# Optimization experiments

Hardware: AMD Instinct MI355X
Metric: run time of the kernel (lower is better)

Reference implementation:

```python
import jax, jax.numpy as jnp
from jax import lax
import numpy as np

D_MODEL = 1024
BATCH = 8
SEQ = 8192
DEPTH = 2

CTX_LEN = 256
GRID_W = 64
HEAD_DIM = 64
ROPE_THETA = 10000.0
NORM_EPS = 1e-6
A_HEADS = 8
A_KV_HEADS = 2
B_HEADS = 8
B_KV_HEADS = 2
WINDOW = 128
BLOCK = 128
AB_Q_COLS = (A_HEADS + B_HEADS) * HEAD_DIM
AB_KV_COLS = 2 * (A_KV_HEADS + B_KV_HEADS) * HEAD_DIM
AB_IN = AB_Q_COLS + AB_KV_COLS
AB_OUT = (A_HEADS + B_HEADS) * HEAD_DIM
C_HEADS = 12
C_WIDTH = C_HEADS * HEAD_DIM
DECAY_LORA = 64
ICLR_LORA = 64
GATE_LORA = 128
LNX_EPS = 64e-5
C_SPLITS = (C_WIDTH, C_WIDTH, C_WIDTH, DECAY_LORA, DECAY_LORA, ICLR_LORA, ICLR_LORA, GATE_LORA)
C_IN = sum(C_SPLITS)
D_GROUPS = 4
D_GROUP_DIM = 64
D_WIDTH = D_GROUPS * D_GROUP_DIM
POOL_WINDOWS = (2, 4, 8, 16)
CD_IN = C_IN + D_WIDTH
CD_OUT = C_WIDTH + D_WIDTH
FFN_HIDDEN = -(-8 * D_MODEL // (3 * 256)) * 256


def rms_norm(x, gain, eps=NORM_EPS):
    xf = x.astype(jnp.float32)
    y = xf * lax.rsqrt(jnp.mean(xf * xf, axis=-1, keepdims=True) + eps)
    return (y * gain.astype(jnp.float32)).astype(x.dtype)


def modulate(h, shift, scale):
    return h * (1.0 + scale) + shift


def swiglu(h, w_in, w_out):
    gate, up = jnp.split(h @ w_in, 2, axis=-1)
    return (jax.nn.silu(gate) * up) @ w_out


def axial_rope_tables(n):
    rows = n // GRID_W
    row = jnp.repeat(jnp.arange(rows, dtype=jnp.float32), GRID_W)
    col = jnp.tile(jnp.arange(GRID_W, dtype=jnp.float32), rows)
    n_freq = HEAD_DIM // 4
    inv = ROPE_THETA ** (-jnp.arange(n_freq, dtype=jnp.float32) / n_freq)
    ang = jnp.concatenate([row[:, None] * inv[None, :], col[:, None] * inv[None, :]], axis=-1)
    return jnp.cos(ang), jnp.sin(ang)


def apply_rope(x, cos, sin):
    half = x.shape[-1] // 2
    xf = x.astype(jnp.float32)
    x1, x2 = xf[..., :half], xf[..., half:]
    c = cos[None, :, None, :]
    s = sin[None, :, None, :]
    return jnp.concatenate([x1 * c - x2 * s, x2 * c + x1 * s], axis=-1).astype(x.dtype)


def _heads(z, h):
    return z.reshape(z.shape[0], z.shape[1], h, HEAD_DIM)


def gqa_attend(q, k, v, mask=None, sink=None):
    b, m, hq, d = q.shape
    hkv = k.shape[2]
    g = hq // hkv
    qg = q.reshape(b, m, hkv, g, d)
    s = jnp.einsum("bmkgd,bskd->bkgms", qg, k, preferred_element_type=jnp.float32) * (d ** -0.5)
    if mask is not None:
        s = jnp.where(mask, s, -jnp.inf)
    if sink is not None:
        sk = jnp.broadcast_to(sink.astype(jnp.float32).reshape(1, hkv, g, 1, 1), s.shape[:-1] + (1,))
        s = jnp.concatenate([s, sk], axis=-1)
    p = jax.nn.softmax(s, axis=-1)
    if sink is not None:
        p = p[..., :-1]
    o = jnp.einsum("bkgms,bskd->bmkgd", p.astype(v.dtype), v)
    return o.reshape(b, m, hq * d)


def window_attention(q, k, v, kc, vc, sink):
    b, n, hq, d = q.shape
    n_ctx = kc.shape[1]
    span = BLOCK + 2 * WINDOW
    kp = jnp.pad(k, ((0, 0), (WINDOW, WINDOW), (0, 0), (0, 0)))
    vp = jnp.pad(v, ((0, 0), (WINDOW, WINDOW), (0, 0), (0, 0)))
    r_idx = jnp.arange(BLOCK)
    s_idx = jnp.arange(span)
    ctx_mask = jnp.ones((BLOCK, n_ctx), dtype=bool)

    def one_block(i):
        start = i * BLOCK
        qb = lax.dynamic_slice_in_dim(q, start, BLOCK, axis=1)
        kb = jnp.concatenate([lax.dynamic_slice_in_dim(kp, start, span, axis=1), kc], axis=1)
        vb = jnp.concatenate([lax.dynamic_slice_in_dim(vp, start, span, axis=1), vc], axis=1)
        qpos = start + r_idx
        kpos = start - WINDOW + s_idx
        local = (jnp.abs(qpos[:, None] - kpos[None, :]) <= WINDOW) & ((kpos >= 0) & (kpos < n))[None, :]
        mask = jnp.concatenate([local, ctx_mask], axis=1)
        return gqa_attend(qb, kb, vb, mask=mask, sink=sink)

    out = lax.map(one_block, jnp.arange(n // BLOCK))
    return jnp.moveaxis(out, 0, 1).reshape(b, n, hq * d)


def global_attention(q, k, v, kc, vc):
    b, n, hq, d = q.shape
    kk = jnp.concatenate([k, kc], axis=1)
    vv = jnp.concatenate([v, vc], axis=1)

    def one_block(i):
        qb = lax.dynamic_slice_in_dim(q, i * BLOCK, BLOCK, axis=1)
        return gqa_attend(qb, kk, vv)

    out = lax.map(one_block, jnp.arange(n // BLOCK))
    return jnp.moveaxis(out, 0, 1).reshape(b, n, hq * d)


def _split_q(p):
    aq, bq = jnp.split(p, [A_HEADS * HEAD_DIM], axis=-1)
    return _heads(aq, A_HEADS), _heads(bq, B_HEADS)


def _split_kv(p):
    a = A_KV_HEADS * HEAD_DIM
    bw = B_KV_HEADS * HEAD_DIM
    ak, av, bk, bv = jnp.split(p, [a, 2 * a, 2 * a + bw], axis=-1)
    return _heads(ak, A_KV_HEADS), _heads(av, A_KV_HEADS), _heads(bk, B_KV_HEADS), _heads(bv, B_KV_HEADS)


def mixer_ab(hl, hc, w_in, q_gain, k_gain, sink, w_out, cos, sin, ctx_out):
    pl = hl @ w_in
    aq, bq = _split_q(pl[..., :AB_Q_COLS])
    ak, av, bk, bv = _split_kv(pl[..., AB_Q_COLS:])
    aq = apply_rope(aq, cos, sin)
    ak = apply_rope(ak, cos, sin)
    bq = apply_rope(rms_norm(bq, q_gain), cos, sin)
    bk = apply_rope(rms_norm(bk, k_gain), cos, sin)
    pc = hc @ (w_in if ctx_out else w_in[:, AB_Q_COLS:])
    ak_c, av_c, bk_c, bv_c = _split_kv(pc[..., -AB_KV_COLS:])
    bk_c = rms_norm(bk_c, k_gain)
    ya = window_attention(aq, ak, av, ak_c, av_c, sink)
    yb = global_attention(bq, bk, bv, bk_c, bv_c)
    out_l = jnp.concatenate([ya, yb], axis=-1) @ w_out
    if not ctx_out:
        return out_l, None
    aq_c, bq_c = _split_q(pc[..., :AB_Q_COLS])
    ya_c = gqa_attend(aq_c, ak_c, av_c, sink=sink)
    yb_c = gqa_attend(rms_norm(bq_c, q_gain), bk_c, bv_c)
    out_c = jnp.concatenate([ya_c, yb_c], axis=-1) @ w_out
    return out_l, out_c


def token_shift_centred(u):
    up = jnp.pad(u, ((0, 0), (1, 1), (0, 0)))
    return 0.5 * (up[:, :-2] + up[:, 2:])


def rwkv_prepare(pc, mu, w0, w2, a0, a2, g2, k_k, k_a):
    b, t, _ = pc.shape
    pc = pc.astype(jnp.float32)
    pc = pc + (token_shift_centred(pc) - pc) * mu
    r, k, v, xw_f, xw_b, xa_f, xa_b, xg = jnp.split(pc, np.cumsum(C_SPLITS)[:-1], axis=-1)
    g = jax.nn.sigmoid(xg) @ g2
    kk = _heads(k * k_k, C_HEADS)
    kk = kk / jnp.maximum(jnp.sqrt(jnp.sum(kk * kk, axis=-1, keepdims=True)), 1e-12)
    dirs = []
    for d, (xw, xa) in enumerate(((xw_f, xa_f), (xw_b, xa_b))):
        w_log = -jax.nn.softplus(-(w0[d] + jnp.tanh(xw) @ w2[d])) - 0.5
        a = jax.nn.sigmoid(a0[d] + xa @ a2[d])
        k_d = k * (1.0 + (a - 1.0) * k_a)
        decay = jnp.exp(-jnp.exp(w_log))
        dirs.append((_heads(decay, C_HEADS), _heads(k_d, C_HEADS), kk * _heads(a, C_HEADS)))
    return _heads(r, C_HEADS), _heads(v, C_HEADS), kk, g, dirs


def rwkv7_scan(s0, decay, k, v, kk, bvec, r, reverse):
    xs = (decay, k, v, kk, bvec) + (() if r is None else (r,))
    xs = tuple(jnp.moveaxis(z, 1, 0) for z in xs)

    def step(S, inp):
        w_t, k_t, v_t, kk_t, b_t = inp[:5]
        sa = jnp.einsum("bhvk,bhk->bhv", S, -kk_t)
        S = S * w_t[:, :, None, :] + sa[..., None] * b_t[:, :, None, :] + v_t[..., None] * k_t[:, :, None, :]
        y = None if r is None else jnp.einsum("bhvk,bhk->bhv", S, inp[5])
        return S, y

    s_fin, ys = lax.scan(step, s0, xs, reverse=reverse)
    return s_fin, (None if r is None else jnp.moveaxis(ys, 0, 1))


def rwkv_bidirectional(prep, s0_f, s0_b, with_output):
    r, v, kk, g, dirs = prep
    outs = []
    finals = []
    for (decay, k_d, b_d), s0, rev in zip(dirs, (s0_f, s0_b), (False, True)):
        s_fin, y = rwkv7_scan(s0, decay, k_d, v, kk, b_d, r if with_output else None, rev)
        finals.append(s_fin)
        outs.append(y)
    y = outs[0] + outs[1] if with_output else None
    return y, finals[0], finals[1]


def rwkv_output(y, prep, lnx_w, lnx_b, r_k):
    r, v, kk, g, dirs = prep
    b, t = y.shape[:2]
    mean = jnp.mean(y, axis=-1, keepdims=True)
    var = jnp.mean(jnp.square(y - mean), axis=-1, keepdims=True)
    yn = ((y - mean) * lax.rsqrt(var + LNX_EPS)).reshape(b, t, C_WIDTH) * lnx_w + lnx_b
    bonus = sum(jnp.sum(r * k_d * r_k, axis=-1, keepdims=True) * v for (_, k_d, _) in dirs)
    return (yn + bonus.reshape(b, t, C_WIDTH)) * g


def multiscale_pool(u, pool_w, pool_scale):
    b, t, _ = u.shape
    uf = u.astype(jnp.float32).reshape(b, t, D_GROUPS, D_GROUP_DIM)
    cs = jnp.pad(jnp.cumsum(uf, axis=1), ((0, 0), (1, 0), (0, 0), (0, 0)))
    pos = jnp.arange(t)
    outs = []
    for gi, w in enumerate(POOL_WINDOWS):
        lo = jnp.clip(pos - w // 2, 0, t)
        hi = jnp.clip(pos + (w - 1 - w // 2) + 1, 0, t)
        csg = cs[:, :, gi]
        mean = (csg[:, hi] - csg[:, lo]) / (hi - lo).astype(jnp.float32)[None, :, None]
        outs.append(mean - uf[:, :, gi])
    pooled = jnp.stack(outs, axis=2)
    y = jnp.einsum("btgi,gio->btgo", pooled, pool_w.astype(jnp.float32)).reshape(b, t, D_WIDTH)
    return (y * pool_scale).astype(u.dtype)


def mixer_cd(hl, hc, w_in, mu, w0, w2, a0, a2, g2, k_k, k_a, r_k, lnx_w, lnx_b,
             pool_w, pool_scale, w_out, ctx_out):
    rw = (mu, w0, w2, a0, a2, g2, k_k, k_a)
    b = hl.shape[0]
    pl = hl @ w_in
    pc = hc @ (w_in if ctx_out else w_in[:, :C_IN])
    prep_c = rwkv_prepare(pc[..., :C_IN], *rw)
    zeros = jnp.zeros((b, C_HEADS, HEAD_DIM, HEAD_DIM), jnp.float32)
    yc, s_f, s_b = rwkv_bidirectional(prep_c, zeros, zeros, ctx_out)
    prep_l = rwkv_prepare(pl[..., :C_IN], *rw)
    yl, _, _ = rwkv_bidirectional(prep_l, s_f, s_b, True)
    out_l = jnp.concatenate([rwkv_output(yl, prep_l, lnx_w, lnx_b, r_k).astype(hl.dtype),
                             multiscale_pool(pl[..., C_IN:], pool_w, pool_scale)], axis=-1) @ w_out
    if not ctx_out:
        return out_l, None
    out_c = jnp.concatenate([rwkv_output(yc, prep_c, lnx_w, lnx_b, r_k).astype(hc.dtype),
                             multiscale_pool(pc[..., C_IN:], pool_w, pool_scale)], axis=-1) @ w_out
    return out_l, out_c


def setup_inputs(seed: int = 0) -> dict:
    key = jax.random.key(seed)
    keys = iter(jax.random.split(key, 32))
    f32 = jnp.float32
    n_even = (DEPTH + 1) // 2
# ... rest of the reference not shown
```

## Files before the change

kernel.hip:

```cpp
#include <hip/hip_runtime.h>
#include <hip/hip_cooperative_groups.h>
#include <cstdio>
#include <cstdint>
namespace cg = cooperative_groups;

typedef unsigned short bf16_t;
typedef short bf16x8 __attribute__((ext_vector_type(8)));
typedef float f32x4 __attribute__((ext_vector_type(4)));
typedef float f32x16 __attribute__((ext_vector_type(16)));
typedef float f32x2 __attribute__((ext_vector_type(2)));
typedef unsigned u32x4 __attribute__((ext_vector_type(4)));
typedef unsigned u32x2 __attribute__((ext_vector_type(2)));
#define DI __device__ __forceinline__

constexpr int NLAT = 65536, NCTX = 2048, NTOK = NLAT + NCTX, DM = 1024, SEQ = 8192, CTXL = 256;
constexpr int FFH = 2816, CDIN = 2944, KVLEN = SEQ + CTXL;
constexpr float EPS = 1e-6f, LNX_EPS = 64e-5f;
constexpr float QSCALE = 0.125f * 1.4426950408889634f, LOG2E = 1.4426950408889634f;

constexpr size_t MB = 1u << 20;
constexpr size_t OFF_WAB_IN = 0, OFF_WAB_OUT = 3 * MB, OFF_WCD_IN = 5 * MB, OFF_WCD_OUT = 11 * MB, OFF_WFFN_IN = 13 * MB, OFF_WFFN_OUT = 35 * MB,
                 OFF_WG2 = 46 * MB, OFF_MOD = 47 * MB, OFF_MODP = 48 * MB, OFF_ROPE = 52 * MB, OFF_XLC = 53 * MB, OFF_H = 61 * MB, OFF_BIG = 193 * MB;
constexpr size_t OFF_PL0 = OFF_BIG, OFF_KB = OFF_BIG + 198 * MB, OFF_VT = OFF_BIG + 231 * MB;
constexpr size_t OFF_HID = OFF_BIG;
// ... 88 lines not shown
        const unsigned voA = (unsigned)(lr * lda + lc * 8), voB = (unsigned)(lr * ldb + lc * 8);
        f32x16 acc[2][4];
#pragma unroll
        for (int i = 0; i < 2; ++i)
#pragma unroll
            for (int j = 0; j < 4; ++j)
#pragma unroll
                for (int r = 0; r < 16; ++r) acc[i][j][r] = 0.f;
        u32x4 ra[4], rb[8];
#pragma unroll
        for (int i = 0; i < 4; ++i) ra[i] = *(const u32x4*)((Au + (size_t)(32 * i) * lda) + voA);
#pragma unroll
        for (int i = 0; i < 8; ++i) rb[i] = *(const u32x4*)((Bu + (size_t)(32 * i) * ldb) + voB);
        for (int kt = 0; kt < nk; ++kt) {
#pragma unroll
            for (int i = 0; i < 4; ++i) *(u32x4*)(lds + swz(lr + 32 * i, lc)) = ra[i];
#pragma unroll
            for (int i = 0; i < 8; ++i) *(u32x4*)(lds + 16384 + swz(lr + 32 * i, lc)) = rb[i];
            __syncthreads();
            if (kt + 1 < nk) {
#pragma unroll
                for (int i = 0; i < 4; ++i) ra[i] = *(const u32x4*)((Au + (size_t)(32 * i) * lda + (kt + 1) * 64) + voA);
#pragma unroll
                for (int i = 0; i < 8; ++i) rb[i] = *(const u32x4*)((Bu + (size_t)(32 * i) * ldb + (kt + 1) * 64) + voB);
            }
            __builtin_amdgcn_s_setprio(1);
#pragma unroll 2
            for (int ks = 0; ks < 4; ++ks) {
                bf16x8 af[2], bfr[4];
                const unsigned xo = (c0 ^ (unsigned)(2 * ks)) << 4;
#pragma unroll
                for (int i = 0; i < 2; ++i) af[i] = *(const bf16x8*)(lds + (roA + xo) + i * 4096);
#pragma unroll
                for (int j = 0; j < 4; ++j) bfr[j] = *(const bf16x8*)(lds + (roB + xo) + j * 4096);
#pragma unroll
                for (int i = 0; i < 2; ++i)
#pragma unroll
                    for (int j = 0; j < 4; ++j) acc[i][j] = MFMA32(af[i], bfr[j], acc[i][j]);
            }
            __builtin_amdgcn_s_setprio(0);
            __syncthreads();
        }
        int lane_e = lane; asm volatile("" : "+v"(lane_e));
        epi.template operator()<4>(acc, tm * 128 + wm * 64, tn * 256 + wn * 128, lane_e);
    }
}

DI int cu(int r) { return (r & 3) + 8 * (r >> 2); }
struct EpiStoreBf16 {
    bf16_t* C; int ldc;
    template <int NI> DI void operator()(const f32x16 (&acc)[2][NI], int row0, int col0, int lane) const {
        if (col0 >= ldc) return;
        const unsigned lo = (unsigned)(4 * (lane >> 5) * ldc + (lane & 31));
        bf16_t* base = C + (size_t)row0 * ldc + col0;
#pragma unroll
        for (int mi = 0; mi < 2; ++mi)
#pragma unroll
            for (int ni = 0; ni < NI; ++ni)
#pragma unroll
                for (int r = 0; r < 16; ++r) (base + (size_t)(32 * mi + cu(r)) * ldc + 32 * ni)[lo] = f2bf(acc[mi][ni][r]);
    }
};
struct EpiResidual {
    const float* srcL; const float* srcC; float* dstL; float* dstC; const float* mod; int gate_idx;
    template <int NI> DI void operator()(const f32x16 (&acc)[2][NI], int row0, int col0, int lane) const {
        const bool lat = row0 < NLAT;
        const float* src = (lat ? srcL + (size_t)row0 * DM : srcC + (size_t)(row0 - NLAT) * DM) + col0;
        float* dst = (lat ? dstL + (size_t)row0 * DM : dstC + (size_t)(row0 - NLAT) * DM) + col0;
        const float* g = mod + ((lat ? (row0 >> 13) : 8) * 6 + gate_idx) * 1024 + col0;
        const unsigned l31 = lane & 31, lo = (unsigned)(4 * (lane >> 5) * DM) + l31;
#pragma unroll
        for (int ni = 0; ni < NI; ++ni) {
            const float gv = (g + 32 * ni)[l31];
            float sv[32];
#pragma unroll
            for (int q = 0; q < 32; ++q) sv[q] = (src + (32 * (q >> 4) + cu(q & 15)) * DM + 32 * ni)[lo];
#pragma unroll
            for (int q = 0; q < 32; ++q) (dst + (32 * (q >> 4) + cu(q & 15)) * DM + 32 * ni)[lo] = sv[q] + gv * acc[q >> 4][ni][q & 15];
            asm volatile("" ::: "memory");
        }
    }
};
struct EpiInprojL0 {
    bf16_t* C; const float* qgain; const float* ct; const float* st;
    template <int NI> DI void operator()(const f32x16 (&acc)[2][NI], int row0, int col0, int lane) const {
        const int l31 = lane & 31, lh = lane >> 5;
        const unsigned lo = (unsigned)(4 * lh * 1536 + l31);
        bf16_t* base = C + (size_t)row0 * 1536 + col0;
        if (col0 >= 1024) {
#pragma unroll
            for (int mi = 0; mi < 2; ++mi)
#pragma unroll
                for (int ni = 0; ni < NI; ++ni)
#pragma unroll
                    for (int r = 0; r < 16; ++r) (base + (size_t)(32 * mi + cu(r)) * 1536 + 32 * ni)[lo] = f2bf(acc[mi][ni][r]);
            return;
        }
        const bool lat = row0 < NLAT, isB = col0 >= 512;
        const int tlane = (row0 & 8191) + 4 * lh;
        const float g1 = qgain[l31], g2 = qgain[l31 + 32];
#pragma unroll
        for (int mi = 0; mi < 2; ++mi)
#pragma unroll
            for (int r = 0; r < 16; ++r) {
                float c = 1.f, sn = 0.f;
                if (lat) { const int t = tlane + 32 * mi + cu(r); const int pos = l31 < 16 ? (t >> 6) : (t & 63); c = ct[pos * 16 + (l31 & 15)]; sn = st[pos * 16 + (l31 & 15)]; }
#pragma unroll
                for (int hp = 0; hp < NI / 2; ++hp) {
                    float x1 = acc[mi][2 * hp][r], x2 = acc[mi][2 * hp + 1][r];
                    if (isB) {
                        float ss = x1 * x1 + x2 * x2;
#pragma unroll
                        for (int o = 16; o > 0; o >>= 1) ss += __shfl_xor(ss, o);
                        const float rs = rsqrtf(ss * (1.0f / 64.0f) + EPS);
                        x1 = x1 * rs * g1; x2 = x2 * rs * g2;
                    }
                    const float o1 = x1 * c - x2 * sn, o2 = x2 * c + x1 * sn;
                    bf16_t* p = base + (size_t)(32 * mi + cu(r)) * 1536 + 64 * hp;
                    p[lo] = f2bf(o1 * QSCALE); (p + 32)[lo] = f2bf(o2 * QSCALE);
                }
            }
    }
};
struct EpiSwiglu {
    bf16_t* Hd;
    template <int NI> DI void operator()(const f32x16 (&acc)[2][NI], int row0, int col0, int lane) const {
        const unsigned lo = (unsigned)(4 * (lane >> 5) * FFH + (lane & 31));
        bf16_t* base = Hd + (size_t)row0 * FFH + (col0 >> 1);
#pragma unroll
        for (int pr = 0; pr < NI / 2; ++pr)
#pragma unroll
            for (int mi = 0; mi < 2; ++mi)
#pragma unroll
                for (int r = 0; r < 16; ++r) { const float g = acc[mi][2 * pr][r], u = acc[mi][2 * pr + 1][r]; (base + (32 * mi + cu(r)) * FFH + 32 * pr)[lo] = f2bf(g * sigmoidf_(g) * u); }
    }
};
struct EpiGateMul {
    bf16_t* Y;
    template <int NI> DI void operator()(const f32x16 (&acc)[2][NI], int row0, int col0, int lane) const {
        const unsigned lo = (unsigned)(4 * (lane >> 5) * DM + (lane & 31));
        bf16_t* base = Y + (size_t)row0 * DM + col0;
#pragma unroll
        for (int mi = 0; mi < 2; ++mi)
#pragma unroll
            for (int ni = 0; ni < NI; ++ni)
#pragma unroll
                for (int r = 0; r < 16; ++r) { bf16_t* p = base + (32 * mi + cu(r)) * DM + 32 * ni; p[lo] = f2bf(bf2f(p[lo]) * acc[mi][ni][r]); }
    }
};

DI void transpose_tile(const float* __restrict__ W, int ldw, int K, bf16_t* __restrict__ Wt, int k0, int n0, int ffn_map, float* t  ) {
    const int tid = otid();
    {
        const int n = tid & 63; int src = n0 + n;
        if (ffn_map) { const int np = n0 + n; const int j32 = np >> 6, s = (np >> 5) & 1, i = np & 31; src = s * FFH + j32 * 32 + i; }
#pragma unroll
        for (int i = 0; i < 16; ++i) { const int k = i * 4 + (tid >> 6); t[k * 65 + n] = W[(size_t)(k0 + k) * ldw + src]; }
    }
    __syncthreads();
#pragma unroll
    for (int i = 0; i < 2; ++i) {
        const int n = (tid >> 3) + 32 * i, kc = tid & 7;
        u32x4 v;
        v.x = pk2(t[(kc * 8 + 0) * 65 + n], t[(kc * 8 + 1) * 65 + n]); v.y = pk2(t[(kc * 8 + 2) * 65 + n], t[(kc * 8 + 3) * 65 + n]);
        v.z = pk2(t[(kc * 8 + 4) * 65 + n], t[(kc * 8 + 5) * 65 + n]); v.w = pk2(t[(kc * 8 + 6) * 65 + n], t[(kc * 8 + 7) * 65 + n]);
        *(u32x4*)(Wt + (size_t)(n0 + n) * K + k0 + kc * 8) = v;
    }
    __syncthreads();
}
DI void prep_phase(const Params& P, unsigned char* lds) {
    float* t = (float*)lds;
    unsigned char* ws = P.ws;
    for (int j = blockIdx.x; j < 5880; j += gridDim.x) {
        const float* W; int ldw, K, Nout, map = 0, jj = j; bf16_t* Wt;
        if (jj < 384) { W = P.ab_w_in; ldw = 1536; K = 1024; Nout = 1536; Wt = (bf16_t*)(ws + OFF_WAB_IN); }
        else if ((jj -= 384) < 256) { W = P.ab_w_out; ldw = 1024; K = 1024; Nout = 1024; Wt = (bf16_t*)(ws + OFF_WAB_OUT); }
        else if ((jj -= 256) < 736) { W = P.cd_w_in; ldw = CDIN; K = 1024; Nout = CDIN; Wt = (bf16_t*)(ws + OFF_WCD_IN); }
        else if ((jj -= 736) < 256) { W = P.cd_w_out; ldw = 1024; K = 1024; Nout = 1024; Wt = (bf16_t*)(ws + OFF_WCD_OUT); }
        else if ((jj -= 256) < 2816) { const int l = jj / 1408; jj -= l * 1408; W = P.ffn_w_in + (size_t)l * 1024 * 5632; ldw = 5632; K = 1024; Nout = 5632; map = 1; Wt = (bf16_t*)(ws + OFF_WFFN_IN + l * WFFN_IN_SZ); }
        else if ((jj -= 2816) < 1408) { const int l = jj / 704; jj -= l * 704; W = P.ffn_w_out + (size_t)l * FFH * 1024; ldw = 1024; K = FFH; Nout = 1024; Wt = (bf16_t*)(ws + OFF_WFFN_OUT + l * WFFN_OUT_SZ); }
        else { jj -= 1408; W = P.cd_g2; ldw = 768; K = 128; Nout = 768; Wt = (bf16_t*)(ws + OFF_WG2); }
        const int nNt = Nout / 64; const int kt = jj / nNt, nt = jj - kt * nNt;
// ... 382 lines not shown
            float ss = 0.f, bonus = 0.f;
#pragma unroll
            for (int j = 0; j < 4; ++j) { const f32x4 kkc = *(const f32x4*)(cw + 64 + 16 * cq + 4 * j);
#pragma unroll
                for (int e = 0; e < 4; ++e) { const float kr = xm[4 * j + e] * kkc[e]; ss += kr * kr; } }
            ss = quad_sum(ss);
            const float inv = __builtin_amdgcn_rcpf(fmaxf(__builtin_amdgcn_sqrtf(ss), 1e-12f));
#pragma unroll
            for (int j = 0; j < 4; ++j) {
                asm volatile("" ::: "memory");
                const f32x4 a0 = *(const f32x4*)(cw + 16 * cq + 4 * j), kkc = *(const f32x4*)(cw + 64 + 16 * cq + 4 * j),
                            kac = *(const f32x4*)(cw + 128 + 16 * cq + 4 * j), rkc = *(const f32x4*)(cw + 192 + 16 * cq + 4 * j), mr = *(const f32x4*)(mur + 4 * j);
                const f32x4 pre = *(const f32x4*)(prep_ + 4 * j);
                f32x4 vkd, vb, vkk;
#pragma unroll
                for (int e = 0; e < 4; ++e) {
                    const int ix = 4 * j + e, jj = ix >> 3, ee = (ix & 7) >> 1; const bool hi = ix & 1;
                    const float r1 = hi ? hi16(rr_[1][jj][ee]) : lo16(rr_[1][jj][ee]), r0 = hi ? hi16(rr_[0][jj][ee]) : lo16(rr_[0][jj][ee]), r2 = hi ? hi16(rr_[2][jj][ee]) : lo16(rr_[2][jj][ee]);
                    const float r = r1 + (0.5f * (r0 + r2) - r1) * mr[e];
                    const float a = sigmoidf_(a0[e] + pre[e]);
                    const float kk = xm[ix] * kkc[e] * inv, kd = xm[ix] * (1.0f + (a - 1.0f) * kac[e]);
                    bonus += r * kd * rkc[e]; vkd[e] = kd; vb[e] = kk * a; vkk[e] = kk;
                }
                *(f32x4*)(o + 1024 + 4 * j) = vkd; *(f32x4*)(o + 2048 + 4 * j) = vb; *(f32x4*)(o + 3072 + 4 * j) = vkk;
            }
            bonus = quad_sum(bonus);
            if (c >= 16 && cq == 0 && half == 0) BON[(size_t)(seqrow0 + t) * 12 + h] = bonus;
        } else {
#pragma unroll
            for (int j = 0; j < 4; ++j) {
                asm volatile("" ::: "memory");
                const f32x4 w0 = *(const f32x4*)(cw + 16 * cq + 4 * j), mr = *(const f32x4*)(mur + 4 * j);
                const f32x4 pre = *(const f32x4*)(prep_ + 4 * j);
                f32x4 vw, vr, vv;
#pragma unroll
                for (int e = 0; e < 4; ++e) {
                    const int ix = 4 * j + e, jj = ix >> 3, ee = (ix & 7) >> 1; const bool hi = ix & 1;
                    const float r1 = hi ? hi16(rr_[1][jj][ee]) : lo16(rr_[1][jj][ee]), r0 = hi ? hi16(rr_[0][jj][ee]) : lo16(rr_[0][jj][ee]), r2 = hi ? hi16(rr_[2][jj][ee]) : lo16(rr_[2][jj][ee]);
                    vr[e] = r1 + (0.5f * (r0 + r2) - r1) * mr[e];
                    const float xs = -(w0[e] + pre[e]); const float sp = fmaxf(xs, 0.f) + 0.6931471805599453f * __builtin_amdgcn_logf(1.0f + __builtin_amdgcn_exp2f(-1.4426950408889634f * fabsf(xs)));
                    vw[e] = __builtin_amdgcn_exp2f(-1.4426950408889634f * __builtin_amdgcn_exp2f(-1.4426950408889634f * (sp + 0.5f))); vv[e] = xm[ix];
                }
                *(f32x4*)(o + 4 * j) = vw; *(f32x4*)(o + 4096 + 4 * j) = vr; *(f32x4*)(o + 5120 + 4 * j) = vv;
            }
        }
    };
    auto flush_y = [&](int c) __attribute__((always_inline)) {
        int seqrow0, len, t0; chunk_info(c, seqrow0, len, t0);
        const int p = tid - 128, tok = p >> 3, rl = (p & 7) * 4, rg = 32 * half + rl;
        const f32x4 a = *(const f32x4*)(ybuf + (c & 1) * 512 + tok * 32 + rl);
        u32x2 w; w.x = pk2(a.x, a.y); w.y = pk2(a.z, a.w);
        *(u32x2*)(Yd + (size_t)(seqrow0 + t0 + tok) * 768 + 64 * h + rg) = w;
    };
    struct SV { f32x4 kk[2], bv[2], kd[2], w[2], rr[2]; float v0, v1; };
#define SLOAD(S, TK) { const float* base_ = bb + (TK) * 64 + 8 * q8; \
        S.kk[0] = *(const f32x4*)(base_ + 3072); S.kk[1] = *(const f32x4*)(base_ + 3076); \
        S.bv[0] = *(const f32x4*)(base_ + 2048); S.bv[1] = *(const f32x4*)(base_ + 2052); S.kd[0] = *(const f32x4*)(base_ + 1024); S.kd[1] = *(const f32x4*)(base_ + 1028); \
        S.w[0] = *(const f32x4*)(base_); S.w[1] = *(const f32x4*)(base_ + 4); S.rr[0] = *(const f32x4*)(base_ + 4096); S.rr[1] = *(const f32x4*)(base_ + 4100); \
        S.v0 = bb[5 * 1024 + (TK) * 64 + r0]; S.v1 = bb[5 * 1024 + (TK) * 64 + r1]; }
#define SSTEP(S, TK) { \
        f32x2 a0 = {0.f, 0.f}, a1 = {0.f, 0.f}; \
        _Pragma("unroll") for (int j = 0; j < 4; ++j) { const f32x2 kj = {S.kk[j >> 1][2 * (j & 1)], S.kk[j >> 1][2 * (j & 1) + 1]}; a0 += S0[j] * kj; a1 += S1[j] * kj; } \
        const float sa0 = -oct_sum(a0.x + a0.y), sa1 = -oct_sum(a1.x + a1.y); \
        f32x2 y0 = {0.f, 0.f}, y1 = {0.f, 0.f}; \
        _Pragma("unroll") for (int j = 0; j < 4; ++j) { const int jj = j >> 1, e = 2 * (j & 1); \
            const f32x2 wj = {S.w[jj][e], S.w[jj][e + 1]}, bj = {S.bv[jj][e], S.bv[jj][e + 1]}, kj = {S.kd[jj][e], S.kd[jj][e + 1]}, rj = {S.rr[jj][e], S.rr[jj][e + 1]}; \
            S0[j] = S0[j] * wj + (bj * sa0 + kj * S.v0); S1[j] = S1[j] * wj + (bj * sa1 + kj * S.v1); \
            y0 += S0[j] * rj; y1 += S1[j] * rj; } \
        const float yy0 = oct_sum(y0.x + y0.y), yy1 = oct_sum(y1.x + y1.y); \
        if (q8 == 0) { yb[(TK) * 32 + (r0 & 31)] = yy0; yb[(TK) * 32 + (r1 & 31)] = yy1; } }
    auto scan_chunk = [&](int c) __attribute__((always_inline)) {
        const float* bb = buf + (c & 1) * 6144; float* yb = ybuf + (c & 1) * 512;
        const int t0s = dir ? 15 : 0, dt = dir ? -1 : 1;
        SV A, B;
        SLOAD(A, t0s)
        for (int ii = 0; ii < 16; ii += 2) {
            const int ta = t0s + dt * ii, tb = ta + dt, tc = tb + dt;
            SLOAD(B, tb)
            SSTEP(A, ta)
            if (ii + 2 < 16) SLOAD(A, tc)
            SSTEP(B, tb)
        }
    };
    if (__builtin_amdgcn_readfirstlane(wave) < 2) __builtin_amdgcn_s_setprio(2);
    if (wave >= 2) { issue_loads(0); produce(0); issue_loads(1); }
    __syncthreads();
    for (int c = 0; c < NCH; ++c) {
        if (wave < 2) { if (MODE != 1) scan_chunk(c); }
        else if (MODE != 2) {
            if (c >= 17) flush_y(c - 1);
            if (c + 1 < NCH) produce(c + 1);
            if (c + 2 < NCH) issue_loads(c + 2);
        }
        __syncthreads();
    }
    if (wave >= 2) flush_y(NCH - 1);
    __builtin_amdgcn_s_setprio(0);
    __syncthreads();
}

DI void pool_units(const Params& P, int first, int stride, unsigned char* lds) {
    const bf16_t* PL = (const bf16_t*)(P.ws + OFF_PL1); bf16_t* Y = (bf16_t*)(P.ws + OFF_H); bf16_t* AG = (bf16_t*)(P.ws + OFF_AG);
    float* pl = (float*)lds;
    const int tid = otid(), g = tid >> 6, i = tid & 63;
    float pw[64];
#pragma unroll
    for (int ii = 0; ii < 64; ++ii) pw[ii] = P.cd_pool_w[(size_t)(g * 64 + ii) * 64 + i];
    const float scale = P.cd_pool_scale[tid];
    const int wl = 1 << g, wr = 1 << g;
    float mug[8];
#pragma unroll
    for (int j = 0; j < 8; ++j) mug[j] = P.cd_mu[2560 + 8 * (tid & 15) + j];
    for (int u = first; u < NLAT / 32; u += stride) {
        const int row0 = u * 32, b = row0 >> 13, t0 = row0 & 8191;
        const bf16_t* col = PL + (size_t)(b * SEQ) * CDIN + 2688 + tid;
        __syncthreads();
        {
            int lo = t0 - wl < 0 ? 0 : t0 - wl, hi = t0 + wr > SEQ ? SEQ : t0 + wr;
            float sum = 0.f;
            for (int s = lo; s < hi; ++s) sum += bf2f(col[(size_t)s * CDIN]);
            for (int tok = 0; tok < 32; ++tok) {
                const int t = t0 + tok;
                lo = t - wl < 0 ? 0 : t - wl; hi = t + wr > SEQ ? SEQ : t + wr;
                pl[tok * 256 + tid] = sum / (float)(hi - lo) - bf2f(col[(size_t)t * CDIN]);
                if (t + wr < SEQ) sum += bf2f(col[(size_t)(t + wr) * CDIN]);
                if (t - wl >= 0) sum -= bf2f(col[(size_t)(t - wl) * CDIN]);
            }
        }
        __syncthreads();
        for (int tok = 0; tok < 32; ++tok) {
            const float* pp = pl + tok * 256 + g * 64; float acc = 0.f;
#pragma unroll
            for (int ii = 0; ii < 16; ++ii) { const f32x4 v = *(const f32x4*)(pp + 4 * ii); acc += v.x * pw[4 * ii] + v.y * pw[4 * ii + 1] + v.z * pw[4 * ii + 2] + v.w * pw[4 * ii + 3]; }
            Y[(size_t)(row0 + tok) * DM + 768 + tid] = f2bf(acc * scale);
        }
#pragma unroll
        for (int hh = 0; hh < 2; ++hh) {
            const int tok = (tid >> 4) + 16 * hh, t = t0 + tok;
            float xv[8]; mix8(PL + (size_t)(row0 + tok) * CDIN + 2560 + 8 * (tid & 15), t > 0, t + 1 < SEQ, mug, xv);
            u32x4 w; w.x = pk2(sigmoidf_(xv[0]), sigmoidf_(xv[1])); w.y = pk2(sigmoidf_(xv[2]), sigmoidf_(xv[3])); w.z = pk2(sigmoidf_(xv[4]), sigmoidf_(xv[5])); w.w = pk2(sigmoidf_(xv[6]), sigmoidf_(xv[7]));
            *(u32x4*)(AG + (size_t)(row0 + tok) * 128 + 8 * (tid & 15)) = w;
        }
    }
    __syncthreads();
}
DI void scan_phase(const Params& P, unsigned char* lds) {
    const int G = gridDim.x;
#ifndef SCAN_REP
#define SCAN_REP 1
#endif
#ifdef SCAN_PROBE
    for (int c = blockIdx.x; c < 384; c += G) scan_chain<SCAN_PROBE>(P, c, lds);
#endif
    for (int c = blockIdx.x; c < 384; c += G) scan_chain<0>(P, c, lds);
    if (G > 384) { if ((int)blockIdx.x >= 384) pool_units(P, blockIdx.x - 384, G - 384, lds); }
    else pool_units(P, blockIdx.x, G, lds);
}
DI void zpass_phase(const Params& P) {
    const bf16_t* PL = (const bf16_t*)(P.ws + OFF_PL1); const bf16_t* YF = (const bf16_t*)(P.ws + OFF_YF); const bf16_t* YB = (const bf16_t*)(P.ws + OFF_YB);
    const float* BON = (const float*)(P.ws + OFF_BONUS); bf16_t* Y = (bf16_t*)(P.ws + OFF_H);
    const int tid = otid(), hw = tid >> 5, i = tid & 31;
    const int stride = gridDim.x * 8;
    for (int task0 = blockIdx.x * 8 + hw; task0 < NLAT * 12; task0 += 4 * stride) {
        unsigned ya[4], yb[4]; float bon[4]; unsigned short vr[4][6];
#pragma unroll
        for (int u = 0; u < 4; ++u) {
            const int task = task0 + u * stride; const bool ok = task < NLAT * 12;
// ... 24 lines not shown
            if (ok) *(unsigned*)(Y + (size_t)row * DM + c) = pk2(z0, z1);
        }
    }
}


constexpr size_t OFF_BAR = OFF_ROPE + 512 * 1024;
#define XB_TMO      128
#define XB_XCNT(j)  (256  + 64 * (j))
#define XB_XSUB(j)  (1280 + 64 * (j))
#define XB_XGEN(j)  (2304 + 64 * (j))
#define XB_TOP      3328
#define XB_TOPGEN   3392
#define XCD_BAR_WORDS 3456
#define XB_SPIN_CAP (1u << 22)
DI unsigned xb_ld(unsigned* p)              { return __hip_atomic_load(p, __ATOMIC_RELAXED, __HIP_MEMORY_SCOPE_AGENT); }
DI unsigned xb_add(unsigned* p, unsigned v) { return __hip_atomic_fetch_add(p, v, __ATOMIC_RELAXED, __HIP_MEMORY_SCOPE_AGENT); }
DI unsigned xb_xcc_id() { return (unsigned)__builtin_amdgcn_s_getreg((3 << 11) | 20) & 0xFu; }
#define XB_SPIN(cond, bar) do { unsigned _sp = 0; while (cond) { __builtin_amdgcn_s_sleep(1); \
    if ((++_sp & 255u) == 0u) { if (xb_ld(&(bar)[XB_TMO])) break; if (_sp > XB_SPIN_CAP) { atomicAdd(&(bar)[XB_TMO], 1u); break; } } } } while (0)
struct XcdBar { unsigned* bar; unsigned x, nloc, nx; };
DI void xcd_barrier(const XcdBar& b) {
    asm volatile("s_waitcnt vmcnt(0)" ::: "memory");
    __syncthreads();
    if (threadIdx.x == 0) {
        unsigned* bar = b.bar;
        __builtin_amdgcn_s_waitcnt(0);
        const unsigned nloc = b.nloc, nx = b.nx;
        const unsigned old = xb_add(&bar[XB_XSUB(b.x)], 1u);
        const unsigned gen = old / nloc;
        if (old + 1u == (gen + 1u) * nloc) {
            __builtin_amdgcn_fence(__ATOMIC_RELEASE, "agent");
            asm volatile("s_waitcnt vmcnt(0)" ::: "memory");
            const unsigned og = xb_add(&bar[XB_TOP], 1u);
            const unsigned tg = og / nx;
            if (og + 1u == (tg + 1u) * nx) xb_add(&bar[XB_TOPGEN], 1u);
            else XB_SPIN(xb_ld(&bar[XB_TOPGEN]) == tg, bar);
            __builtin_amdgcn_fence(__ATOMIC_ACQUIRE, "agent");
            xb_add(&bar[XB_XGEN(b.x)], 1u);
            asm volatile("s_waitcnt vmcnt(0)" ::: "memory");
        } else {
            XB_SPIN(xb_ld(&bar[XB_XGEN(b.x)]) == gen, bar);
            __builtin_amdgcn_fence(__ATOMIC_ACQUIRE, "agent");
            asm volatile("s_waitcnt vmcnt(0)" ::: "memory");
        }
    }
    __syncthreads();
}

#ifndef PHASE_MASK
#define PHASE_MASK 0xffff
#endif
#ifndef PHASE_LIMIT
#define PHASE_LIMIT 100
#endif
#ifndef REP_IDX
#define REP_IDX -1
#endif
#ifndef REP_N
#define REP_N 2
#endif
#define PH(n, idx) if ((((PHASE_MASK) >> (n)) & 1) && ((idx) < (PHASE_LIMIT) || (n) == 8))
__global__ void __launch_bounds__(256, 2) fwd_megakernel(Params P) {
    __shared__ __attribute__((aligned(16))) unsigned char lds[65536];
    cg::grid_group grid = cg::this_grid();
    XcdBar xb; xb.bar = (unsigned*)(P.ws + OFF_BAR); xb.x = xb_xcc_id();
    if (threadIdx.x == 0) (void)xb_add(&xb.bar[XB_XCNT(xb.x)], 1u);
    unsigned char* ws = P.ws;
    const float* MOD = (const float*)(ws + OFF_MOD);
    bf16_t* H = (bf16_t*)(ws + OFF_H);
    float* XLC = (float*)(ws + OFF_XLC);
    PH(0, 0) prep_phase(P, lds);
    grid.sync();
    {
        unsigned mine = 0u, cnt = 0u;
#pragma unroll
        for (unsigned j = 0; j < 16; ++j) { const unsigned c = xb_ld(&xb.bar[XB_XCNT(j)]); cnt += (c > 0u) ? 1u : 0u; mine = (j == xb.x) ? c : mine; }
        xb.nloc = __builtin_amdgcn_readfirstlane(mine > 0u ? mine : 1u); xb.nx = __builtin_amdgcn_readfirstlane(cnt > 0u ? cnt : 1u);
    }
    PH(1, 1) modfinal_phase(P);
    xcd_barrier(xb);
    PH(2, 2) rownorm_phase(P.x, P.ctx, NTOK, P.norm_gain, MOD, 0, 1, H);
    xcd_barrier(xb);
    PH(3, 3) gemm256_phase((const bf16_t*)H, DM, (const bf16_t*)(ws + OFF_WAB_IN), DM, NTOK, 1536, DM, EpiInprojL0{(bf16_t*)(ws + OFF_PL0), P.ab_q_gain, (const float*)(ws + OFF_ROPE), (const float*)(ws + OFF_ROPE) + 2048}, lds);
    xcd_barrier(xb);
    PH(4, 4) qkprep_phase(P);
    xcd_barrier(xb);
    PH(5, 5) attn_phase(P, lds);
#if REP_IDX == 5
    { xcd_barrier(xb); attn_phase(P, lds); }
#endif
    xcd_barrier(xb);
    PH(3, 6) gemm256_phase((const bf16_t*)H, DM, (const bf16_t*)(ws + OFF_WAB_OUT), DM, NTOK, DM, DM, EpiResidual{P.x, P.ctx, P.out, XLC, MOD, 2}, lds);
    xcd_barrier(xb);
    PH(2, 7) rownorm_phase(P.out, XLC, NTOK, P.norm_gain + 1024, MOD, 3, 4, H);
    xcd_barrier(xb);
    PH(3, 8) gemm256_phase((const bf16_t*)H, DM, (const bf16_t*)(ws + OFF_WFFN_IN), DM, NTOK, 5632, DM, EpiSwiglu{(bf16_t*)(ws + OFF_HID)}, lds);
#if REP_IDX == 8
    { xcd_barrier(xb); gemm256_phase((const bf16_t*)H, DM, (const bf16_t*)(ws + OFF_WFFN_IN), DM, NTOK, 5632, DM, EpiSwiglu{(bf16_t*)(ws + OFF_HID)}, lds); }
#endif
    xcd_barrier(xb);
    PH(3, 9) gemm256_phase((const bf16_t*)(ws + OFF_HID), FFH, (const bf16_t*)(ws + OFF_WFFN_OUT), FFH, NTOK, DM, FFH, EpiResidual{P.out, XLC, P.out, XLC, MOD, 5}, lds);
    xcd_barrier(xb);
    const float* MOD1 = MOD + 9 * 6144;
    PH(2, 10) rownorm_phase(P.out, XLC, NTOK, P.norm_gain + 2048, MOD1, 0, 1, H);
    xcd_barrier(xb);
    PH(3, 11) gemm256_phase((const bf16_t*)H, DM, (const bf16_t*)(ws + OFF_WCD_IN), DM, NTOK, 3072, DM, EpiStoreBf16{(bf16_t*)(ws + OFF_PL1), CDIN}, lds);
    xcd_barrier(xb);
    PH(6, 12) scan_phase(P, lds);
#if REP_IDX == 12
    { xcd_barrier(xb); scan_phase(P, lds); }
#endif
    xcd_barrier(xb);
    PH(7, 13) zpass_phase(P);
    xcd_barrier(xb);
    PH(3, 14) gemm256_phase((const bf16_t*)(ws + OFF_AG), 128, (const bf16_t*)(ws + OFF_WG2), 128, NLAT, 768, 128, EpiGateMul{H}, lds);
    xcd_barrier(xb);
    PH(3, 15) gemm256_phase((const bf16_t*)H, DM, (const bf16_t*)(ws + OFF_WCD_OUT), DM, NLAT, DM, DM, EpiResidual{P.out, XLC, P.out, XLC, MOD1, 2}, lds);
    xcd_barrier(xb);
    PH(2, 16) rownorm_phase(P.out, XLC, NLAT, P.norm_gain + 3072, MOD1, 3, 4, H);
    xcd_barrier(xb);
    PH(3, 17) gemm256_phase((const bf16_t*)H, DM, (const bf16_t*)(ws + OFF_WFFN_IN + WFFN_IN_SZ), DM, NLAT, 5632, DM, EpiSwiglu{(bf16_t*)(ws + OFF_HID)}, lds);
    xcd_barrier(xb);
    PH(3, 18) gemm256_phase((const bf16_t*)(ws + OFF_HID), FFH, (const bf16_t*)(ws + OFF_WFFN_OUT + WFFN_OUT_SZ), FFH, NLAT, DM, FFH, EpiResidual{P.out, XLC, P.out, XLC, MOD1, 5}, lds);
    xcd_barrier(xb);
    PH(8, 19) finalnorm_phase(P);
}

extern "C" void kernel_launch(void* const* d_in, const int* in_sizes, int n_in, void* d_out, int out_size, void* d_ws, size_t ws_size, hipStream_t stream) {
    static int grid_blocks = 0;
    if (!grid_blocks) {
        int dev = 0, cus = 0, per_cu = 0;
        hipGetDevice(&dev);
        hipDeviceGetAttribute(&cus, hipDeviceAttributeMultiprocessorCount, dev);
        hipOccupancyMaxActiveBlocksPerMultiprocessor(&per_cu, (const void*)fwd_megakernel, 256, 0);
        if (per_cu < 1) per_cu = 1;
        if (per_cu > 2) per_cu = 2;
        grid_blocks = cus * per_cu;
    }
    Params p{};
    const float** pp = (const float**)&p;
    for (int i = 0; i < 30; ++i) pp[i] = (const float*)d_in[i];
    p.out = (float*)d_out; p.ws = (unsigned char*)d_ws;
    (void)hipMemsetAsync((unsigned char*)d_ws + OFF_BAR, 0, XCD_BAR_WORDS * 4, stream);
    void* args[] = {&p};
    hipError_t e = hipLaunchCooperativeKernel((const void*)fwd_megakernel, dim3(grid_blocks), dim3(256), args, 0, stream);
    if (e != hipSuccess) fprintf(stderr, "cooperative launch failed: %s (grid %d)\n", hipGetErrorString(e), grid_blocks);
}
```

Measured before the change: 9.573 ms.

## Fuse K/V RMSNorm, rotary and transpose into in-projection GEMM epilogue

```diff
diff --git a/kernel.hip b/kernel.hip
--- a/kernel.hip
+++ b/kernel.hip
@@ -194,22 +194,61 @@
     }
 };
 struct EpiInprojL0 {
-    bf16_t* C; const float* qgain; const float* ct; const float* st;
+    bf16_t* C; const float* qgain; const float* ct; const float* st; const float* kgain; bf16_t* KB; bf16_t* VT;
     template <int NI> DI void operator()(const f32x16 (&acc)[2][NI], int row0, int col0, int lane) const {
         const int l31 = lane & 31, lh = lane >> 5;
         const unsigned lo = (unsigned)(4 * lh * 1536 + l31);
         bf16_t* base = C + (size_t)row0 * 1536 + col0;
+        const bool lat = row0 < NLAT;
+        const int tlane = (row0 & 8191) + 4 * lh;
         if (col0 >= 1024) {
+            const int j = (col0 - 1024) >> 7;
+            const int bb = lat ? (row0 >> 13) : ((row0 - NLAT) >> 8), pos0 = lat ? (row0 & 8191) : SEQ + ((row0 - NLAT) & 255);
+            if (j & 1) {
+#pragma unroll
+                for (int hp = 0; hp < NI / 2; ++hp) {
+                    bf16_t* vb = VT + ((size_t)(bb * 4 + 2 * (j >> 1) + hp) * 64) * KVLEN + pos0;
+                    const unsigned vlo = (unsigned)(l31 * KVLEN + 8 * lh);
+#pragma unroll
+                    for (int mi = 0; mi < 2; ++mi)
+#pragma unroll
+                        for (int g = 0; g < 4; ++g) {
+                            bf16_t* p = vb + 16 * (2 * mi + (g >> 1)) + 4 * (g & 1);
+                            u32x2 w1, w2;
+                            w1.x = pk2(acc[mi][2 * hp][4 * g], acc[mi][2 * hp][4 * g + 1]); w1.y = pk2(acc[mi][2 * hp][4 * g + 2], acc[mi][2 * hp][4 * g + 3]);
+                            w2.x = pk2(acc[mi][2 * hp + 1][4 * g], acc[mi][2 * hp + 1][4 * g + 1]); w2.y = pk2(acc[mi][2 * hp + 1][4 * g + 2], acc[mi][2 * hp + 1][4 * g + 3]);
+                            *(u32x2*)(p + vlo) = w1; *(u32x2*)(p + (size_t)32 * KVLEN + vlo) = w2;
+                        }
+                }
+                return;
+            }
+            const bool isBk = j == 2;
+            const float kg1 = kgain[l31], kg2 = kgain[l31 + 32];
+            const unsigned klo = (unsigned)(4 * lh * 64 + l31);
 #pragma unroll
             for (int mi = 0; mi < 2; ++mi)
 #pragma unroll
-                for (int ni = 0; ni < NI; ++ni)
-#pragma unroll
-                    for (int r = 0; r < 16; ++r) (base + (size_t)(32 * mi + cu(r)) * 1536 + 32 * ni)[lo] = f2bf(acc[mi][ni][r]);
+                for (int r = 0; r < 16; ++r) {
+                    float c = 1.f, sn = 0.f;
+                    if (lat) { const int t = tlane + 32 * mi + cu(r); const int pos = l31 < 16 ? (t >> 6) : (t & 63); c = ct[pos * 16 + (l31 & 15)]; sn = st[pos * 16 + (l31 & 15)]; }
+#pragma unroll
+                    for (int hp = 0; hp < NI / 2; ++hp) {
+                        float x1 = acc[mi][2 * hp][r], x2 = acc[mi][2 * hp + 1][r];
+                        if (isBk) {
+                            float ss = x1 * x1 + x2 * x2;
+#pragma unroll
+                            for (int o = 16; o > 0; o >>= 1) ss += __shfl_xor(ss, o);
+                            const float rs = rsqrtf(ss * (1.0f / 64.0f) + EPS);
+                            x1 = x1 * rs * kg1; x2 = x2 * rs * kg2;
+                        }
+                        const float o1 = x1 * c - x2 * sn, o2 = x2 * c + x1 * sn;
+                        bf16_t* p = KB + ((size_t)(bb * 4 + 2 * (j >> 1) + hp) * KVLEN + pos0 + 32 * mi + cu(r)) * 64;
+                        p[klo] = f2bf(o1); (p + 32)[klo] = f2bf(o2);
+                    }
+                }
             return;
         }
-        const bool lat = row0 < NLAT, isB = col0 >= 512;
-        const int tlane = (row0 & 8191) + 4 * lh;
+        const bool isB = col0 >= 512;
         const float g1 = qgain[l31], g2 = qgain[l31 + 32];
 #pragma unroll
         for (int mi = 0; mi < 2; ++mi)
@@ -758,7 +797,7 @@
             SSTEP(B, tb)
         }
     };
-    if (__builtin_amdgcn_readfirstlane(wave) < 2) __builtin_amdgcn_s_setprio(2);
+    if (__builtin_amdgcn_readfirstlane(wave) < 2) __builtin_amdgcn_s_setprio(2); else __builtin_amdgcn_s_setprio(1);
     if (wave >= 2) { issue_loads(0); produce(0); issue_loads(1); }
     __syncthreads();
     for (int c = 0; c < NCH; ++c) {
@@ -949,9 +988,7 @@
     xcd_barrier(xb);
     PH(2, 2) rownorm_phase(P.x, P.ctx, NTOK, P.norm_gain, MOD, 0, 1, H);
     xcd_barrier(xb);
-    PH(3, 3) gemm256_phase((const bf16_t*)H, DM, (const bf16_t*)(ws + OFF_WAB_IN), DM, NTOK, 1536, DM, EpiInprojL0{(bf16_t*)(ws + OFF_PL0), P.ab_q_gain, (const float*)(ws + OFF_ROPE), (const float*)(ws + OFF_ROPE) + 2048}, lds);
-    xcd_barrier(xb);
-    PH(4, 4) qkprep_phase(P);
+    PH(3, 3) gemm256_phase((const bf16_t*)H, DM, (const bf16_t*)(ws + OFF_WAB_IN), DM, NTOK, 1536, DM, EpiInprojL0{(bf16_t*)(ws + OFF_PL0), P.ab_q_gain, (const float*)(ws + OFF_ROPE), (const float*)(ws + OFF_ROPE) + 2048, P.ab_k_gain, (bf16_t*)(ws + OFF_KB), (bf16_t*)(ws + OFF_VT)}, lds);
     xcd_barrier(xb);
     PH(5, 5) attn_phase(P, lds);
 #if REP_IDX == 5
```

Measured after the change: 9.522 ms. No clear change (-0.5%).
